# Kernel optimization log

Measured on AMD Instinct MI355X. Metric: run time of the kernel, lower is better.

## Reference

```python
"""Two interleaved layers of a hybrid diffusion / flow-matching backbone with the context treated as an un-noised prefix of the same trunk.

Layer i uses token mixer (i mod 2): mixer 0 = grouped FNet-style 2-D Fourier mixing, mixer 1 = 2-D neighbourhood attention over the latent grid with a learned per-head relative-position bias. Every mixer is followed by a dense SwiGLU FFN. Every sub-layer uses sandwich RMSNorm and adaLN modulation (shift / scale / gate from SiLU(cond) through a per-layer linear map); cond = c for latent tokens and the learned constant c_ctx for context tokens.

Inputs:
  x_prompt (BATCH, SEQ, D_MODEL)            context tokens of group (i)
  x_sample (DEC_BATCH, DEC_SEQ, D_MODEL)    noisy latent tokens of group (ii), flattened grid of width GRID_W
  c        (DEC_BATCH, D_MODEL)             conditioning vectors of group (ii)
  cache_k  (DEC_BATCH, N_NA_LAYERS, PAST_LEN, N_HEADS, HEAD_DIM)  cached context keys of each neighbourhood-attention layer
  cache_v  (DEC_BATCH, N_NA_LAYERS, PAST_LEN, N_HEADS, HEAD_DIM)  cached context values
  c_ctx    (D_MODEL,)                       learned context modulation vector
  weights (stacked per layer / per mixer-layer).
Outputs (tuple):
  y_prompt    (BATCH, SEQ, D_MODEL)
  y_sample    (DEC_BATCH, DEC_SEQ, D_MODEL)
  new_cache_k (BATCH, N_NA_LAYERS, SEQ, N_HEADS, HEAD_DIM)
  new_cache_v (BATCH, N_NA_LAYERS, SEQ, N_HEADS, HEAD_DIM)
"""
import jax, jax.numpy as jnp
from jax import lax

D_MODEL = 1024
BATCH = 32
SEQ = 256
DEPTH = 2
DEC_BATCH = 2
DEC_SEQ = 2048
PAST_LEN = 512

GRID_W = 64
N_MIXERS = 2
N_HEADS = 16
HEAD_DIM = D_MODEL // N_HEADS
N_FOURIER_GROUPS = 4
FOURIER_GROUP = D_MODEL // N_FOURIER_GROUPS
WIN_ROWS_MAX = 8
WIN_COLS = 16
D_FF = -(-8 * D_MODEL // (3 * 256)) * 256
N_FOURIER_LAYERS = (DEPTH + N_MIXERS - 1) // N_MIXERS
N_NA_LAYERS = DEPTH // N_MIXERS
N_NORMS = 4
EPS = 1e-6
Q_BLOCK = 128
NEG_INF = -1e30


def _rmsnorm(x, g):
    xf = x.astype(jnp.float32)
    y = xf * lax.rsqrt(jnp.mean(xf * xf, axis=-1, keepdims=True) + EPS)
    return (y * g.astype(jnp.float32)).astype(x.dtype)


def _modulation(cond, w, b):
    m = jax.nn.silu(cond) @ w + b
    return jnp.split(m[:, None, :], 6, axis=-1)


def _fourier_mix(h, w_out):
    b, s, d = h.shape
    hg = h.astype(jnp.float32).reshape(b, s, N_FOURIER_GROUPS, FOURIER_GROUP)
    f = jnp.fft.fft2(hg, axes=(1, 3)).real
    return f.reshape(b, s, d).astype(h.dtype) @ w_out


def _qkv(h, w_qkv):
    b, s, _ = h.shape
    q, k, v = jnp.split(h @ w_qkv, 3, axis=-1)
    sh = (b, s, N_HEADS, HEAD_DIM)
    return q.reshape(sh), k.reshape(sh), v.reshape(sh)


def _dense_attn(q, k, v):
    b, s, h, dh = q.shape
    scale = dh ** -0.5
    qb = q.reshape(b, s // Q_BLOCK, Q_BLOCK, h, dh).transpose(1, 0, 2, 3, 4)

    def one_block(qi):
        sc = jnp.einsum('bqhd,bkhd->bhqk', qi, k).astype(jnp.float32) * scale
        p = jax.nn.softmax(sc, axis=-1)
        return jnp.einsum('bhqk,bkhd->bqhd', p.astype(v.dtype), v)

    out = lax.map(one_block, qb)
    return out.transpose(1, 0, 2, 3, 4).reshape(b, s, h, dh)


def _na_latent(q, k, v, ck, cv, rpb):
    b, s, h, dh = q.shape
    rows = s // GRID_W
    kr = min(WIN_ROWS_MAX, rows)
    scale = dh ** -0.5
    qg = q.reshape(b, rows, GRID_W, h, dh)
    kg = k.reshape(b, rows, GRID_W, h, dh)
    vg = v.reshape(b, rows, GRID_W, h, dh)
    r = jnp.arange(rows)
    rs = jnp.clip(r - kr // 2, 0, rows - kr)
    row_idx = rs[:, None] + jnp.arange(kr)[None, :]
    kb = kg[:, row_idx]
    vb = vg[:, row_idx]
    col = jnp.arange(GRID_W)
    cs = jnp.clip(col - WIN_COLS // 2, 0, GRID_W - WIN_COLS)
    col_mask = (col[None, :] >= cs[:, None]) & (col[None, :] < cs[:, None] + WIN_COLS)
    dr = row_idx - r[:, None]
    dc = jnp.clip(col[None, :] - col[:, None], -(WIN_COLS - 1), WIN_COLS - 1)
    bias = rpb[:, dr[:, None, :, None] + (WIN_ROWS_MAX - 1), dc[None, :, None, :] + (WIN_COLS - 1)]
    bias = jnp.where(col_mask[None, None, :, None, :], bias.astype(jnp.float32), NEG_INF)
    s_loc = jnp.einsum('brqhd,brikhd->bhrqik', qg, kb).astype(jnp.float32) * scale + bias[None]
    s_loc = s_loc.reshape(b, h, rows, GRID_W, kr * GRID_W)
    s_ctx = jnp.einsum('brqhd,bnhd->bhrqn', qg, ck).astype(jnp.float32) * scale
    p = jax.nn.softmax(jnp.concatenate([s_loc, s_ctx], axis=-1), axis=-1)
    p_loc = p[..., :kr * GRID_W].reshape(b, h, rows, GRID_W, kr, GRID_W).astype(v.dtype)
    p_ctx = p[..., kr * GRID_W:].astype(v.dtype)
    out = (jnp.einsum('bhrqik,brikhd->brqhd', p_loc, vb)
           + jnp.einsum('bhrqn,bnhd->brqhd', p_ctx, cv))
    return out.reshape(b, s, h, dh)


def _swiglu(h, w_gate, w_up, w_down):
    return (jax.nn.silu(h @ w_gate) * (h @ w_up)) @ w_down


def setup_inputs(seed: int = 0) -> dict:
    key = jax.random.key(seed)
    ks = jax.random.split(key, 16)
    f32 = jnp.float32
    n = lambda k, shape, s: (jax.random.normal(k, shape, f32) * s)
    return {
        "x_prompt": n(ks[0], (BATCH, SEQ, D_MODEL), 1.0),
        "x_sample": n(ks[1], (DEC_BATCH, DEC_SEQ, D_MODEL), 1.0),
        "c": n(ks[2], (DEC_BATCH, D_MODEL), 1.0),
        "cache_k": n(ks[3], (DEC_BATCH, N_NA_LAYERS, PAST_LEN, N_HEADS, HEAD_DIM), 1.0),
        "cache_v": n(ks[4], (DEC_BATCH, N_NA_LAYERS, PAST_LEN, N_HEADS, HEAD_DIM), 1.0),
        "c_ctx": n(ks[5], (D_MODEL,), 1.0),
        "ada_w": n(ks[6], (DEPTH, D_MODEL, 6 * D_MODEL), 0.5 * D_MODEL ** -0.5),
        "ada_b": n(ks[7], (DEPTH, 6 * D_MODEL), 0.02),
        "norm_g": 1.0 + n(ks[8], (DEPTH, N_NORMS, D_MODEL), 0.01),
        "fourier_w_out": n(ks[9], (N_FOURIER_LAYERS, D_MODEL, D_MODEL), D_MODEL ** -0.5),
        "na_w_qkv": n(ks[10], (N_NA_LAYERS, D_MODEL, 3 * D_MODEL), D_MODEL ** -0.5),
        "na_rpb": n(ks[11], (N_NA_LAYERS, N_HEADS, 2 * WIN_ROWS_MAX - 1, 2 * WIN_COLS - 1), 0.1),
        "na_w_out": n(ks[12], (N_NA_LAYERS, D_MODEL, D_MODEL), D_MODEL ** -0.5),
        "ffn_w_gate": n(ks[13], (DEPTH, D_MODEL, D_FF), D_MODEL ** -0.5),
        "ffn_w_up": n(ks[14], (DEPTH, D_MODEL, D_FF), D_MODEL ** -0.5),
        "ffn_w_down": n(ks[15], (DEPTH, D_FF, D_MODEL), D_FF ** -0.5),
    }


def reference(x_prompt, x_sample, c, cache_k, cache_v, c_ctx, ada_w, ada_b, norm_g,
              fourier_w_out, na_w_qkv, na_rpb, na_w_out, ffn_w_gate, ffn_w_up, ffn_w_down):
    xp, xs = x_prompt, x_sample
    new_k, new_v = [], []
    for i in range(DEPTH):
        g = norm_g[i]
        sh_mp, sc_mp, gt_mp, sh_fp, sc_fp, gt_fp = _modulation(c_ctx[None, :], ada_w[i], ada_b[i])
        sh_ms, sc_ms, gt_ms, sh_fs, sc_fs, gt_fs = _modulation(c, ada_w[i], ada_b[i])
        hp = _rmsnorm(xp, g[0]) * (1.0 + sc_mp) + sh_mp
        hs = _rmsnorm(xs, g[0]) * (1.0 + sc_ms) + sh_ms
        j = i // N_MIXERS
        if i % N_MIXERS == 0:
            mp = _fourier_mix(hp, fourier_w_out[j])
            ms = _fourier_mix(hs, fourier_w_out[j])
        else:
            qp, kp, vp = _qkv(hp, na_w_qkv[j])
            new_k.append(kp)
            new_v.append(vp)
            op = _dense_attn(qp, kp, vp)
            mp = op.reshape(xp.shape) @ na_w_out[j]
            qs, ks_, vs = _qkv(hs, na_w_qkv[j])
            os_ = _na_latent(qs, ks_, vs, cache_k[:, j], cache_v[:, j], na_rpb[j])
            ms = os_.reshape(xs.shape) @ na_w_out[j]
        xp = xp + gt_mp * _rmsnorm(mp, g[1])
        xs = xs + gt_ms * _rmsnorm(ms, g[1])
        fp = _rmsnorm(xp, g[2]) * (1.0 + sc_fp) + sh_fp
        fs = _rmsnorm(xs, g[2]) * (1.0 + sc_fs) + sh_fs
        xp = xp + gt_fp * _rmsnorm(_swiglu(fp, ffn_w_gate[i], ffn_w_up[i], ffn_w_down[i]), g[3])
        xs = xs + gt_fs * _rmsnorm(_swiglu(fs, ffn_w_gate[i], ffn_w_up[i], ffn_w_down[i]), g[3])
    new_cache_k = jnp.stack(new_k, axis=1)
    new_cache_v = jnp.stack(new_v, axis=1)
    return (xp, xs, new_cache_k, new_cache_v)
```

## Files before the change

kernel.hip:

```cpp
#include <hip/hip_runtime.h>
#include <hip/hip_cooperative_groups.h>
#include <cstdio>
#include <cstdint>
namespace cg = cooperative_groups;

#ifndef MK_N_LAUNCHES
#define MK_N_LAUNCHES 1
#endif

#define LAS __attribute__((address_space(3)))
typedef unsigned short bf16_t;
typedef short bf16x8 __attribute__((ext_vector_type(8)));
typedef float f32x2 __attribute__((ext_vector_type(2)));
typedef float f32x4 __attribute__((ext_vector_type(4)));
typedef float f32x16 __attribute__((ext_vector_type(16)));
typedef unsigned u32x2 __attribute__((ext_vector_type(2)));
typedef unsigned u32x4 __attribute__((ext_vector_type(4)));
typedef __bf16 bf16x2_t __attribute__((ext_vector_type(2)));

constexpr int D = 1024, NP = 8192, NS = 4096, M = NP + NS, SP = 256, SS = 2048, FF = 2816, NH = 16, HD = 64;
constexpr int NPHASE = 16;
constexpr size_t MiB = 1u << 20;
constexpr size_t WS_MOD = 0, WS_CSCH = 256 * 1024, WS_TP = 512 * 1024, WS_KC = 1 * MiB, WS_VCT = 3 * MiB, WS_WF = 5 * MiB, WS_WQKV = 7 * MiB,
                 WS_WO = 13 * MiB, WS_WGU = 15 * MiB, WS_WD = 37 * MiB, WS_H = 48 * MiB, WS_MP = 72 * MiB, WS_U = 96 * MiB, WS_R = 162 * MiB;
constexpr size_t WS_YTP = WS_U, WS_YTS = WS_U + 32 * MiB;
constexpr size_t WS_TS = WS_R, WS_F = WS_R + 16 * MiB;
constexpr size_t WS_Q = WS_R, WS_K = WS_R + 24 * MiB, WS_VT = WS_R + 48 * MiB, WS_END = WS_R + 72 * MiB;
constexpr size_t OUT_X = 0, OUT_CK = (size_t)M * D, OUT_CV = OUT_CK + (size_t)NP * D;

struct Params {
    const float* in[16];
    float* out; unsigned char* ws;
    int ph_lo, ph_hi;
};

__device__ __forceinline__ unsigned pk2(float lo, float hi) { f32x2 v = {lo, hi}; bf16x2_t b = __builtin_convertvector(v, bf16x2_t); return __builtin_bit_cast(unsigned, b); }
__device__ __forceinline__ float bf_lo(unsigned w) { return __uint_as_float(w << 16); }
__device__ __forceinline__ float bf_hi(unsigned w) { return __uint_as_float(w & 0xffff0000u); }
__device__ __forceinline__ float wave_sum(float v) {
#pragma unroll
    for (int o = 1; o < 64; o <<= 1) v += __shfl_xor(v, o);
    return v;
}

namespace pg8 {
constexpr int BM = 256, BK = 64, HALF = 128, HTB = HALF * BK * 2, STAGE_BYTES = 8 * HTB;
__device__ __forceinline__ int lds_byte(int r, int c) { const int st = (r >> 4) * 2 + (c >> 5), rr = r & 15, cc = c & 31, ob = rr * 64 + cc * 2; return st * 1024 + (ob ^ (((ob >> 9) & 1) << 5)); }
__device__ __forceinline__ void stage_rc(int b, int& R, int& C) { const int st = b / 1024, sb = b % 1024, swz = sb ^ (((sb >> 9) & 1) << 5); R = (st >> 1) * 16 + swz / 64; C = (st & 1) * 32 + (swz % 64) / 2; }
__device__ __forceinline__ int perm32(int rho) { const int n = rho >> 4, i = rho & 15; return 8 * (i >> 2) + 4 * n + (i & 3); }

struct UnitDesc { const char* A; const char* B; bf16_t* out; int ldc; int aux; };

__device__ __forceinline__ void tile_order(int L, int nM, int nN, int& pm, int& pn) {
    const int nwg = nM * nN; int wgid = L;
    { const int q = nwg / 8, r = nwg % 8, xcd = wgid % 8, off = wgid / 8; wgid = (xcd < r ? xcd * (q + 1) : r * (q + 1) + (xcd - r) * q) + off; }
    const int nig = 8 * nN, gid = wgid / nig, fm = gid * 8, gsz = (nM - fm) < 8 ? (nM - fm) : 8;
    pm = fm + ((wgid % nig) % gsz); pn = (wgid % nig) / gsz;
}

template <class Epi, class Sched, bool ALIGN_EPI>
__device__ __forceinline__ void gemm_phase(LAS unsigned char* lds, const int lda, const int ldb, const int K, const Sched& S, const Epi& E) {
    const int tid = threadIdx.x, wid = __builtin_amdgcn_readfirstlane(tid >> 6), lane = tid & 63, wr = wid >> 2, wc = wid & 3, fr = lane & 15, fq = lane >> 4;
    const int nt = K / BK;
    unsigned voffA[2], voffB[2];
#pragma unroll
    for (int i = 0; i < 2; ++i) { int R, C; stage_rc(tid * 16 + i * 8192, R, C); const int Rb = (R & ~31) + perm32(R & 31);
        voffA[i] = (unsigned)(R * lda + C) * 2u; voffB[i] = (unsigned)(Rb * ldb + C) * 2u; }
    const size_t kstep = (size_t)(BK * 2);
    const size_t hstepA = (size_t)HALF * lda * 2, hstepB = (size_t)HALF * ldb * 2;
    const unsigned ldsw = (unsigned)wid * 1024u;
    const int aoff = lds_byte(wr * 64 + fr, fq * 8), boff = lds_byte(wc * 32 + fr, fq * 8);
#define PG8_SA(b, h) (((b) * 2 + (h)) * HTB)
#define PG8_SB(b, h) ((4 + (b) * 2 + (h)) * HTB)
#define PG8_STAGE(bufoff, gbase, voff) do { _Pragma("unroll") for (int _i = 0; _i < 2; ++_i) \
        __builtin_amdgcn_global_load_lds((const unsigned*)((const char*)(gbase) + (voff)[_i]), (LAS unsigned*)(lds + (bufoff) + ldsw + _i * 8192), 16, 0, 0); } while (0)
#define PG8_LDA(dst, b, h) do { _Pragma("unroll") for (int m = 0; m < 4; ++m) _Pragma("unroll") for (int k = 0; k < 2; ++k) dst[m][k] = *(const LAS bf16x8*)(lds + PG8_SA(b, h) + aoff + m * 2048 + k * 1024); } while (0)
#define PG8_LDB(dst, b, h) do { _Pragma("unroll") for (int n = 0; n < 2; ++n) _Pragma("unroll") for (int k = 0; k < 2; ++k) dst[n][k] = *(const LAS bf16x8*)(lds + PG8_SB(b, h) + boff + n * 2048 + k * 1024); } while (0)
#define PG8_MMA(ai, bj, At, Bt) do { __builtin_amdgcn_s_setprio(1); _Pragma("unroll") for (int m = 0; m < 4; ++m) _Pragma("unroll") for (int n = 0; n < 2; ++n) _Pragma("unroll") for (int k = 0; k < 2; ++k) \
        acc[ai][bj][m][n] = __builtin_amdgcn_mfma_f32_16x16x32_bf16(Bt[n][k], At[m][k], acc[ai][bj][m][n], 0, 0, 0); __builtin_amdgcn_s_setprio(0); } while (0)
#define PG8_WAIT_V(n) asm volatile("s_waitcnt vmcnt(" #n ")" ::: "memory")
#define PG8_WAIT_L(n) asm volatile("s_waitcnt lgkmcnt(" #n ")" ::: "memory")
#define PG8_BAR __builtin_amdgcn_s_barrier()
#define PG8_SCHED __builtin_amdgcn_sched_barrier(0)
    UnitDesc cur, nxt; int ui = 0;
    if (!S.next(0, cur)) return;
    f32x4 acc[2][2][4][2];
#pragma unroll
    for (int a = 0; a < 2; ++a)
#pragma unroll
        for (int b = 0; b < 2; ++b)
#pragma unroll
            for (int m = 0; m < 4; ++m)
#pragma unroll
                for (int n = 0; n < 2; ++n) acc[a][b][m][n] = (f32x4){0.f, 0.f, 0.f, 0.f};
    bf16x8 At[4][2], B0[2][2], B1[2][2];
    const char* cA = cur.A; const char* cB = cur.B;
    PG8_STAGE(PG8_SB(0, 0), cB, voffB); PG8_STAGE(PG8_SB(0, 1), cB + hstepB, voffB); PG8_STAGE(PG8_SA(0, 0), cA, voffA); PG8_STAGE(PG8_SA(0, 1), cA + hstepA, voffA);
    if (wr == 1) PG8_BAR;
    PG8_WAIT_V(2); PG8_BAR;
    PG8_STAGE(PG8_SB(1, 0), cB + kstep, voffB); PG8_STAGE(PG8_SA(1, 0), cA + kstep, voffA); PG8_STAGE(PG8_SB(1, 1), cB + hstepB + kstep, voffB);
    PG8_WAIT_V(6); PG8_BAR;
    for (;;) {
        const bool has_next = S.next(ui + 1, nxt);
        const char* nA = has_next ? nxt.A : cA; const char* nB = has_next ? nxt.B : cB;
#pragma unroll 1
        for (int t = 0; t < nt; t += 2) {
            const bool last = (t == nt - 2);
            const char* a1 = cA + (size_t)(t + 1) * kstep;
            const char* a2 = last ? nA : cA + (size_t)(t + 2) * kstep; const char* b2 = last ? nB : cB + (size_t)(t + 2) * kstep;
            const char* a3 = a2 + kstep; const char* b3 = b2 + kstep;
            PG8_LDB(B0, 0, 0); PG8_LDB(B1, 0, 1); PG8_SCHED; PG8_LDA(At, 0, 0); PG8_STAGE(PG8_SA(1, 1), a1 + hstepA, voffA);
            PG8_WAIT_V(8); PG8_WAIT_L(0); PG8_BAR; PG8_MMA(0, 0, At, B0); PG8_MMA(0, 1, At, B1); PG8_BAR; PG8_SCHED;
            PG8_LDA(At, 0, 1); PG8_STAGE(PG8_SB(0, 0), b2, voffB); PG8_STAGE(PG8_SB(0, 1), b2 + hstepB, voffB); PG8_STAGE(PG8_SA(0, 0), a2, voffA);
            PG8_WAIT_V(8); PG8_WAIT_L(0); PG8_BAR; PG8_MMA(1, 0, At, B0); PG8_MMA(1, 1, At, B1); PG8_BAR; PG8_SCHED;
            PG8_LDB(B0, 1, 0); PG8_LDB(B1, 1, 1); PG8_SCHED; PG8_LDA(At, 1, 0); PG8_STAGE(PG8_SA(0, 1), a2 + hstepA, voffA);
            PG8_WAIT_V(8); PG8_WAIT_L(0); PG8_BAR; PG8_MMA(0, 0, At, B0); PG8_MMA(0, 1, At, B1); PG8_BAR; PG8_SCHED;
            PG8_LDA(At, 1, 1); PG8_STAGE(PG8_SB(1, 0), b3, voffB); PG8_STAGE(PG8_SB(1, 1), b3 + hstepB, voffB); PG8_STAGE(PG8_SA(1, 0), a3, voffA);
            PG8_WAIT_V(8); PG8_WAIT_L(0); PG8_BAR; PG8_MMA(1, 0, At, B0); PG8_MMA(1, 1, At, B1); PG8_BAR; PG8_SCHED;
        }
        if constexpr (ALIGN_EPI) { if (wr == 0) PG8_BAR; }
        E(acc, cur, wr, wc, fr, fq);
        if (!has_next) break;
#pragma unroll
        for (int a = 0; a < 2; ++a)
#pragma unroll
            for (int b = 0; b < 2; ++b)
#pragma unroll
                for (int m = 0; m < 4; ++m)
#pragma unroll
                    for (int n = 0; n < 2; ++n) acc[a][b][m][n] = (f32x4){0.f, 0.f, 0.f, 0.f};
        cur = nxt; cA = nA; cB = nB; ++ui;
        if constexpr (ALIGN_EPI) { if (wr == 1) PG8_BAR; }
    }
    PG8_WAIT_V(0);
    if constexpr (!ALIGN_EPI) { if (wr == 0) PG8_BAR; }
    PG8_BAR;
#undef PG8_SA
#undef PG8_SB
#undef PG8_STAGE
#undef PG8_LDA
#undef PG8_LDB
#undef PG8_MMA
#undef PG8_WAIT_V
#undef PG8_WAIT_L
#undef PG8_BAR
#undef PG8_SCHED
}

struct EpiStore {
    __device__ __forceinline__ void operator()(const f32x4 (&acc)[2][2][4][2], const UnitDesc& u, int wr, int wc, int fr, int fq) const {
#pragma unroll
        for (int ai = 0; ai < 2; ++ai)
#pragma unroll
            for (int m = 0; m < 4; ++m) { bf16_t* rowp = u.out + (size_t)(ai * HALF + wr * 64 + m * 16 + fr) * u.ldc + wc * 32 + 8 * fq;
#pragma unroll
                for (int bj = 0; bj < 2; ++bj) { const f32x4 v0 = acc[ai][bj][m][0], v1 = acc[ai][bj][m][1];
                    u32x4 w; w.x = pk2(v0[0], v0[1]); w.y = pk2(v0[2], v0[3]); w.z = pk2(v1[0], v1[1]); w.w = pk2(v1[2], v1[3]);
                    *(u32x4*)(rowp + bj * HALF) = w; } }
    }
};
__device__ __forceinline__ float swiglu1(float g, float u) { return g * u * __builtin_amdgcn_rcpf(1.0f + __builtin_amdgcn_exp2f(-1.4426950408889634f * g)); }
struct EpiSwiGLU {
    __device__ __forceinline__ void operator()(const f32x4 (&acc)[2][2][4][2], const UnitDesc& u, int wr, int wc, int fr, int fq) const {
#pragma unroll
        for (int ai = 0; ai < 2; ++ai)
#pragma unroll
            for (int m = 0; m < 4; ++m) { bf16_t* rowp = u.out + (size_t)(ai * HALF + wr * 64 + m * 16 + fr) * u.ldc + wc * 32 + 8 * fq;
                const f32x4 g0 = acc[ai][0][m][0], g1 = acc[ai][0][m][1], u0 = acc[ai][1][m][0], u1 = acc[ai][1][m][1];
                u32x4 w; w.x = pk2(swiglu1(g0[0], u0[0]), swiglu1(g0[1], u0[1])); w.y = pk2(swiglu1(g0[2], u0[2]), swiglu1(g0[3], u0[3]));
                w.z = pk2(swiglu1(g1[0], u1[0]), swiglu1(g1[1], u1[1])); w.w = pk2(swiglu1(g1[2], u1[2]), swiglu1(g1[3], u1[3]));
                *(u32x4*)rowp = w; }
    }
};
struct EpiQKV {
    bf16_t* Q; bf16_t* Kb; bf16_t* VT; float* ck; float* cv;
// ... 116 lines not shown
            if (r < I_F) { W = p.in[9]; N = D; ldt = D; WT = (bf16_t*)(ws + WS_WF); }
            else if ((r -= I_F) < I_QKV) { W = p.in[10]; N = 3 * D; ldt = D; WT = (bf16_t*)(ws + WS_WQKV); }
            else if ((r -= I_QKV) < I_O) { W = p.in[12]; N = D; ldt = D; WT = (bf16_t*)(ws + WS_WO); }
            else if ((r -= I_O) < 2 * I_G) { const int l = r / I_G; r -= l * I_G; W = p.in[13] + (size_t)l * D * FF; N = FF; ldt = D; WT = (bf16_t*)(ws + WS_WGU) + (size_t)l * 2 * FF * D; mode = 1; }
            else if ((r -= 2 * I_G) < 2 * I_G) { const int l = r / I_G; r -= l * I_G; W = p.in[14] + (size_t)l * D * FF; N = FF; ldt = D; WT = (bf16_t*)(ws + WS_WGU) + (size_t)l * 2 * FF * D; mode = 2; }
            else if ((r -= 2 * I_G) < 2 * I_D) { const int l = r / I_D; r -= l * I_D; W = p.in[15] + (size_t)l * FF * D; N = D; ldt = FF; WT = (bf16_t*)(ws + WS_WD) + (size_t)l * D * FF; }
            else { r -= 2 * I_D; const int b = r / I_CV; r -= b * I_CV; W = p.in[4] + (size_t)b * 512 * D; N = D; ldt = 512; WT = (bf16_t*)(ws + WS_VCT) + (size_t)b * D * 512; }
            const int nblk = N / 32, kb = r / nblk, nb = r % nblk, n0 = nb * 32;
            int dst = n0; if (mode) dst = (n0 >> 7) * 256 + (n0 & 127) + (mode == 2 ? 128 : 0);
            transpose_item(W, N, WT, ldt, dst, scr, kb * 64, n0, lane);
        }
    }
    {
        const int gt = bx * 512 + tid, GT = G * 512;
        for (int i = gt; i < 2 * 512 * D / 8; i += GT) { const f32x4 a = ((const f32x4*)p.in[3])[2 * i], b = ((const f32x4*)p.in[3])[2 * i + 1];
            u32x4 o; o.x = pk2(a[0], a[1]); o.y = pk2(a[2], a[3]); o.z = pk2(b[0], b[1]); o.w = pk2(b[2], b[3]); ((u32x4*)(ws + WS_KC))[i] = o; }
        for (int i = gt; i < 512 * 256 / 8; i += GT) { const int row = i >> 5, c0 = (i & 31) * 8, cs = row >> 8, m = row & 255; float v[8];
#pragma unroll
            for (int j = 0; j < 8; ++j) { const float a = (float)((m * (c0 + j)) & 255) * (1.0f / 128.0f); v[j] = cs ? sinpif(a) : cospif(a); }
            u32x4 o; o.x = pk2(v[0], v[1]); o.y = pk2(v[2], v[3]); o.z = pk2(v[4], v[5]); o.w = pk2(v[6], v[7]); ((u32x4*)(ws + WS_CSCH))[i] = o; }
        for (int i = gt; i < 256 * 512 / 8; i += GT) { const int k = i >> 6, c0 = (i & 63) * 8; float v[8];
#pragma unroll
            for (int j = 0; j < 8; ++j) { const int kk = c0 + j, s = kk & 255; const float a = (float)((k * s) & 255) * (1.0f / 128.0f); v[j] = kk < 256 ? cospif(a) : -sinpif(a); }
            u32x4 o; o.x = pk2(v[0], v[1]); o.y = pk2(v[2], v[3]); o.z = pk2(v[4], v[5]); o.w = pk2(v[6], v[7]); ((u32x4*)(ws + WS_TP))[i] = o; }
        for (int i = gt; i < 2048 * 4096 / 8; i += GT) { const int k = i >> 9, c0 = (i & 511) * 8; float v[8];
#pragma unroll
            for (int j = 0; j < 8; ++j) { const int kk = c0 + j, s = kk & 2047; const float a = (float)((k * s) & 2047) * (1.0f / 1024.0f); v[j] = kk < 2048 ? cospif(a) : -sinpif(a); }
            u32x4 o; o.x = pk2(v[0], v[1]); o.y = pk2(v[2], v[3]); o.z = pk2(v[4], v[5]); o.w = pk2(v[6], v[7]); ((u32x4*)(ws + WS_TS))[i] = o; }
    }
}

template <bool HAS_MP, bool HAS_NEXT>
__device__ __forceinline__ void row_phase(const float* xin_p, const float* xin_s, const bf16_t* mp, float* Xout, bf16_t* Hout,
                                          const float* gate, const float* gA, const float* gB, const float* sc, const float* sh) {
    const int tid = threadIdx.x, lane = tid & 63, gw = blockIdx.x * 8 + (tid >> 6), NGW = gridDim.x * 8;
    for (int row = gw; row < M; row += NGW) {
        const int cond = row < NP ? 0 : (row < NP + SS ? 1 : 2);
        const float* xr = row < NP ? xin_p + (size_t)row * D : xin_s + (size_t)(row - NP) * D;
        f32x4 v[4];
#pragma unroll
        for (int j = 0; j < 4; ++j) v[j] = *(const f32x4*)(xr + 4 * lane + 256 * j);
        if constexpr (HAS_MP) {
            f32x4 mv[4]; float s = 0.f;
#pragma unroll
            for (int j = 0; j < 4; ++j) { const u32x2 w = *(const u32x2*)(mp + (size_t)row * D + 4 * lane + 256 * j);
                mv[j] = (f32x4){bf_lo(w.x), bf_hi(w.x), bf_lo(w.y), bf_hi(w.y)}; s += (mv[j][0] * mv[j][0] + mv[j][1] * mv[j][1]) + (mv[j][2] * mv[j][2] + mv[j][3] * mv[j][3]); }
            const float rstd = 1.0f / sqrtf(wave_sum(s) * (1.0f / D) + 1e-6f);
#pragma unroll
            for (int j = 0; j < 4; ++j) { const f32x4 gt = *(const f32x4*)(gate + cond * 6144 + 4 * lane + 256 * j), ga = *(const f32x4*)(gA + 4 * lane + 256 * j);
                v[j] = v[j] + gt * (mv[j] * rstd * ga);
                *(f32x4*)(Xout + (size_t)row * D + 4 * lane + 256 * j) = v[j]; }
        }
        if constexpr (HAS_NEXT) {
            float s = 0.f;
#pragma unroll
            for (int j = 0; j < 4; ++j) s += (v[j][0] * v[j][0] + v[j][1] * v[j][1]) + (v[j][2] * v[j][2] + v[j][3] * v[j][3]);
            const float rstd = 1.0f / sqrtf(wave_sum(s) * (1.0f / D) + 1e-6f);
#pragma unroll
            for (int j = 0; j < 4; ++j) { const int col = 4 * lane + 256 * j;
                const f32x4 gb = *(const f32x4*)(gB + col), s1 = *(const f32x4*)(sc + cond * 6144 + col), s0 = *(const f32x4*)(sh + cond * 6144 + col);
                const f32x4 h = (v[j] * rstd * gb) * (1.0f + s1) + s0;
                u32x2 w; w.x = pk2(h[0], h[1]); w.y = pk2(h[2], h[3]); *(u32x2*)(Hout + (size_t)row * D + col) = w; }
        }
    }
}

__device__ __forceinline__ void attn_phase(const Params& p, LAS unsigned char* lds) {
    const int tid = threadIdx.x, lane = tid & 63, wave = __builtin_amdgcn_readfirstlane(tid >> 6), r = lane & 31, hh = lane >> 5;
    unsigned char* ws = p.ws;
    const bf16_t* Qb = (const bf16_t*)(ws + WS_Q); const bf16_t* Kb = (const bf16_t*)(ws + WS_K); const bf16_t* VT = (const bf16_t*)(ws + WS_VT);
    const bf16_t* Kc = (const bf16_t*)(ws + WS_KC); const bf16_t* VcT = (const bf16_t*)(ws + WS_VCT);
    bf16_t* Ob = (bf16_t*)(ws + WS_Q);
    LAS unsigned char* Kl = lds; LAS unsigned char* Vl = lds + 9216; LAS float* Bl = (LAS float*)(lds + 18432 + 512);
    const int srow = tid >> 3, sch = tid & 7, krho = (srow & ~12) | ((srow & 4) << 1) | ((srow & 8) >> 1);
    const float c2 = 0.125f * 1.4426950408889634f;
    for (int unit = blockIdx.x; unit < 768; unit += gridDim.x) {
        const bool is_na = unit < 256;
        int b, h, qtok, nt, jmin = 0, nloc = 0, rq = 0, half = 0, ktok0;
        if (is_na) { b = unit >> 7; h = (unit >> 3) & 15; const int r0 = (unit & 7) * 4; rq = r0 + (wave >> 1); half = wave & 1;
            jmin = min(max(r0 - 4, 0), 24); const int jmax = min(max(r0 - 1, 0), 24) + 7; nloc = jmax - jmin + 1; nt = nloc + 8;
            qtok = NP + b * SS + rq * 64 + half * 32 + r; ktok0 = NP + b * SS; }
        else { const int u2 = unit - 256; b = u2 >> 4; h = u2 & 15; nt = 4; qtok = b * SP + wave * 32 + r; ktok0 = b * SP; }
        const int rs = min(max(rq - 4, 0), 24);
        __syncthreads();
        if (is_na) { for (int i = tid; i < 15 * 32; i += 512) { const int rr = i >> 5, x = i & 31; Bl[i] = x < 31 ? p.in[11][(h * 15 + rr) * 31 + x] * 1.4426950408889634f : 0.f; } }
        bf16x8 qf[4];
#pragma unroll
        for (int d0 = 0; d0 < 4; ++d0) qf[d0] = *(const bf16x8*)(Qb + (size_t)qtok * D + h * HD + d0 * 16 + hh * 8);
        f32x16 o0, o1;
#pragma unroll
        for (int i = 0; i < 16; ++i) { o0[i] = 0.f; o1[i] = 0.f; }
        float m_run = -1e30f, l_run = 0.f;
        u32x4 kreg, vreg;
#define ATT_LOAD(t) do { const int t_ = (t); const bf16_t* kp; const bf16_t* vp; \
            if (is_na && t_ >= nloc) { const int key0 = (t_ - nloc) * 64; kp = Kc + ((size_t)(b * 512 + key0 + srow)) * D + h * HD + sch * 8; vp = VcT + ((size_t)(b * D + h * HD + srow)) * 512 + key0 + sch * 8; } \
            else { const int tok0 = ktok0 + (is_na ? (jmin + t_) * 64 : t_ * 64); kp = Kb + (size_t)(tok0 + srow) * D + h * HD + sch * 8; vp = VT + (size_t)(h * HD + srow) * M + tok0 + sch * 8; } \
            kreg = *(const u32x4*)kp; vreg = *(const u32x4*)vp; } while (0)
        ATT_LOAD(0);
        for (int t = 0; t < nt; ++t) {
            __syncthreads();
            *(LAS u32x4*)(Kl + krho * 144 + sch * 16) = kreg; *(LAS u32x4*)(Vl + srow * 144 + sch * 16) = vreg;
            __syncthreads();
            if (t + 1 < nt) ATT_LOAD(t + 1);
            const bool local = is_na && t < nloc; const int j = jmin + t;
            if (local && (j < rs || j >= rs + 8)) continue;
            f32x16 p0, p1;
#pragma unroll
            for (int i = 0; i < 16; ++i) { p0[i] = 0.f; p1[i] = 0.f; }
#pragma unroll
            for (int d0 = 0; d0 < 4; ++d0) { const bf16x8 a0 = *(const LAS bf16x8*)(Kl + r * 144 + d0 * 32 + hh * 16), a1 = *(const LAS bf16x8*)(Kl + (32 + r) * 144 + d0 * 32 + hh * 16);
                p0 = __builtin_amdgcn_mfma_f32_32x32x16_bf16(a0, qf[d0], p0, 0, 0, 0); p1 = __builtin_amdgcn_mfma_f32_32x32x16_bf16(a1, qf[d0], p1, 0, 0, 0); }
            if (local) {
                const int qc = half * 32 + r, cs = min(max(qc - 8, 0), 48);
                const LAS float* bp = Bl + (j - rq + 7) * 32 + 8 * hh - qc + 15;
#pragma unroll
                for (int i = 0; i < 16; ++i) { const int kc = 16 * (i >> 3) + (i & 7);
                    const float b0 = bp[kc], b1 = bp[kc + 32];
                    const bool v0 = (unsigned)(kc + 8 * hh - cs) < 16u, v1 = (unsigned)(kc + 32 + 8 * hh - cs) < 16u;
                    p0[i] = v0 ? p0[i] * c2 + b0 : -1e30f; p1[i] = v1 ? p1[i] * c2 + b1 : -1e30f; }
            } else {
#pragma unroll
                for (int i = 0; i < 16; ++i) { p0[i] *= c2; p1[i] *= c2; }
            }
            float mt = fmaxf(p0[0], p1[0]);
#pragma unroll
            for (int i = 1; i < 16; ++i) mt = fmaxf(mt, fmaxf(p0[i], p1[i]));
            mt = fmaxf(mt, __shfl_xor(mt, 32));
            const float m_new = fmaxf(m_run, mt), alpha = __builtin_amdgcn_exp2f(m_run - m_new);
            m_run = m_new;
            float ls = 0.f;
#pragma unroll
            for (int i = 0; i < 16; ++i) { p0[i] = __builtin_amdgcn_exp2f(p0[i] - m_new); p1[i] = __builtin_amdgcn_exp2f(p1[i] - m_new); ls += p0[i] + p1[i]; }
            l_run = l_run * alpha + ls;
#pragma unroll
            for (int i = 0; i < 16; ++i) { o0[i] *= alpha; o1[i] *= alpha; }
            bf16x8 pa[4];
#pragma unroll
            for (int s = 0; s < 2; ++s) { u32x4 w; w.x = pk2(p0[8 * s], p0[8 * s + 1]); w.y = pk2(p0[8 * s + 2], p0[8 * s + 3]); w.z = pk2(p0[8 * s + 4], p0[8 * s + 5]); w.w = pk2(p0[8 * s + 6], p0[8 * s + 7]); pa[s] = __builtin_bit_cast(bf16x8, w);
                u32x4 w2; w2.x = pk2(p1[8 * s], p1[8 * s + 1]); w2.y = pk2(p1[8 * s + 2], p1[8 * s + 3]); w2.z = pk2(p1[8 * s + 4], p1[8 * s + 5]); w2.w = pk2(p1[8 * s + 6], p1[8 * s + 7]); pa[2 + s] = __builtin_bit_cast(bf16x8, w2); }
#pragma unroll
            for (int s = 0; s < 4; ++s) { const bf16x8 v0 = *(const LAS bf16x8*)(Vl + r * 144 + s * 32 + hh * 16), v1 = *(const LAS bf16x8*)(Vl + (32 + r) * 144 + s * 32 + hh * 16);
                o0 = __builtin_amdgcn_mfma_f32_32x32x16_bf16(v0, pa[s], o0, 0, 0, 0); o1 = __builtin_amdgcn_mfma_f32_32x32x16_bf16(v1, pa[s], o1, 0, 0, 0); }
        }
#undef ATT_LOAD
        const float inv = 1.0f / (l_run + __shfl_xor(l_run, 32));
        bf16_t* orow = Ob + (size_t)qtok * D + h * HD + 4 * hh;
#pragma unroll
        for (int g = 0; g < 4; ++g) { u32x2 w; w.x = pk2(o0[4 * g] * inv, o0[4 * g + 1] * inv); w.y = pk2(o0[4 * g + 2] * inv, o0[4 * g + 3] * inv); *(u32x2*)(orow + 8 * g) = w;
            u32x2 w2; w2.x = pk2(o1[4 * g] * inv, o1[4 * g + 1] * inv); w2.y = pk2(o1[4 * g + 2] * inv, o1[4 * g + 3] * inv); *(u32x2*)(orow + 32 + 8 * g) = w2; }
    }
    __syncthreads();
}

__global__ void __launch_bounds__(512, 2) mega_fwd(Params p) {
    extern __shared__ __attribute__((aligned(16))) unsigned char lds_raw[];
    LAS unsigned char* lds = (LAS unsigned char*)lds_raw;
    unsigned char* ws = p.ws;
    const int G = gridDim.x, c = blockIdx.x, lo = p.ph_lo, hi = p.ph_hi;
    const float* mod = (const float*)(ws + WS_MOD);
    const float* norm_g = p.in[8];
    bf16_t* H = (bf16_t*)(ws + WS_H); bf16_t* MPb = (bf16_t*)(ws + WS_MP); bf16_t* U = (bf16_t*)(ws + WS_U);
    float* X = p.out + OUT_X;
#ifndef PH_MASK
#define PH_MASK 0xffff
#endif
#define IN(k) (((PH_MASK >> (k)) & 1) && lo <= (k) && (k) < hi)
#define SEAM(k) do { if ((k) + 1 < hi) cg::this_grid().sync(); } while (0)

    if (IN(0)) { phase_prologue(p, lds); SEAM(0); }
    if (IN(1)) {
        row_phase<false, true>(p.in[0], p.in[1], nullptr, nullptr, H, nullptr, nullptr, norm_g, mod + 1 * D, mod + 0 * D);
        SEAM(1);
    }
    if (IN(2)) {
        pg8::ChDftSched S{G, c, (const char*)(ws + WS_CSCH), (const char*)H, (bf16_t*)(ws + WS_YTP), (bf16_t*)(ws + WS_YTS)};
        pg8::gemm_phase<pg8::EpiStore, pg8::ChDftSched, true>(lds, 256, D, 256, S, pg8::EpiStore{});
        SEAM(2);
    }
    if (IN(3)) {
        { pg8::SeqSSched S{c, (const char*)(ws + WS_TS), (const char*)(ws + WS_YTS), (bf16_t*)(ws + WS_F)};
          pg8::gemm_phase<pg8::EpiStore, pg8::SeqSSched, true>(lds, 4096, 4096, 4096, S, pg8::EpiStore{}); }
        { pg8::SeqPSched S{G, c, (const char*)(ws + WS_TP), (const char*)(ws + WS_YTP), (bf16_t*)(ws + WS_F)};
          pg8::gemm_phase<pg8::EpiStore, pg8::SeqPSched, true>(lds, 512, 512, 512, S, pg8::EpiStore{}); }
        SEAM(3);
    }
    if (IN(4)) {
        pg8::GSched S{48, 4, G, c, (const char*)(ws + WS_F), (size_t)256 * D * 2, (const char*)(ws + WS_WF), (size_t)256 * D * 2, MPb, (size_t)256 * D, 256, D};
        pg8::gemm_phase<pg8::EpiStore, pg8::GSched, true>(lds, D, D, D, S, pg8::EpiStore{});
        SEAM(4);
    }
    if (IN(5)) {
        row_phase<true, true>(p.in[0], p.in[1], MPb, X, H, mod + 2 * D, norm_g + 1 * D, norm_g + 2 * D, mod + 4 * D, mod + 3 * D);
        SEAM(5);
    }
    if (IN(6)) {
        pg8::GSched S{48, 22, G, c, (const char*)H, (size_t)256 * D * 2, (const char*)(ws + WS_WGU), (size_t)256 * D * 2, U, (size_t)256 * FF, 128, FF};
        pg8::gemm_phase<pg8::EpiSwiGLU, pg8::GSched, true>(lds, D, D, D, S, pg8::EpiSwiGLU{});
        SEAM(6);
    }
    if (IN(7)) {
        pg8::GSched S{48, 4, G, c, (const char*)U, (size_t)256 * FF * 2, (const char*)(ws + WS_WD), (size_t)256 * FF * 2, MPb, (size_t)256 * D, 256, D};
        pg8::gemm_phase<pg8::EpiStore, pg8::GSched, true>(lds, FF, FF, FF, S, pg8::EpiStore{});
        SEAM(7);
    }
    if (IN(8)) {
        row_phase<true, true>(X, X + (size_t)NP * D, MPb, X, H, mod + 5 * D, norm_g + 3 * D, norm_g + 4 * D, mod + 3 * 6144 + 1 * D, mod + 3 * 6144 + 0 * D);
        SEAM(8);
    }
    if (IN(9)) {
        pg8::GSched S{48, 12, G, c, (const char*)H, (size_t)256 * D * 2, (const char*)(ws + WS_WQKV), (size_t)256 * D * 2, nullptr, 0, 0, D};
        pg8::EpiQKV E{(bf16_t*)(ws + WS_Q), (bf16_t*)(ws + WS_K), (bf16_t*)(ws + WS_VT), p.out + OUT_CK, p.out + OUT_CV};
        pg8::gemm_phase<pg8::EpiQKV, pg8::GSched, true>(lds, D, D, D, S, E);
        SEAM(9);
    }
    if (IN(10)) { attn_phase(p, lds); SEAM(10); }
    if (IN(11)) {
        pg8::GSched S{48, 4, G, c, (const char*)(ws + WS_Q), (size_t)256 * D * 2, (const char*)(ws + WS_WO), (size_t)256 * D * 2, MPb, (size_t)256 * D, 256, D};
        pg8::gemm_phase<pg8::EpiStore, pg8::GSched, true>(lds, D, D, D, S, pg8::EpiStore{});
        SEAM(11);
    }
    if (IN(12)) {
        row_phase<true, true>(X, X + (size_t)NP * D, MPb, X, H, mod + 3 * 6144 + 2 * D, norm_g + 5 * D, norm_g + 6 * D, mod + 3 * 6144 + 4 * D, mod + 3 * 6144 + 3 * D);
        SEAM(12);
    }
    if (IN(13)) {
        pg8::GSched S{48, 22, G, c, (const char*)H, (size_t)256 * D * 2, (const char*)(ws + WS_WGU) + (size_t)2 * FF * D * 2, (size_t)256 * D * 2, U, (size_t)256 * FF, 128, FF};
        pg8::gemm_phase<pg8::EpiSwiGLU, pg8::GSched, true>(lds, D, D, D, S, pg8::EpiSwiGLU{});
        SEAM(13);
    }
    if (IN(14)) {
        pg8::GSched S{48, 4, G, c, (const char*)U, (size_t)256 * FF * 2, (const char*)(ws + WS_WD) + (size_t)D * FF * 2, (size_t)256 * FF * 2, MPb, (size_t)256 * D, 256, D};
        pg8::gemm_phase<pg8::EpiStore, pg8::GSched, true>(lds, FF, FF, FF, S, pg8::EpiStore{});
        SEAM(14);
    }
    if (IN(15)) {
        row_phase<true, false>(X, X + (size_t)NP * D, MPb, X, nullptr, mod + 3 * 6144 + 5 * D, norm_g + 7 * D, nullptr, nullptr, nullptr);
    }
#undef IN
#undef SEAM
}

constexpr int LDS_BYTES = 147456;
extern "C" void kernel_launch(void* const* d_in, const int* in_sizes, int n_in, void* d_out, int out_size, void* d_ws, size_t ws_size, hipStream_t stream) {
    static int grid = 0;
    if (grid == 0) {
        int dev = 0, cus = 0, per_cu = 0;
        hipGetDevice(&dev);
        hipDeviceGetAttribute(&cus, hipDeviceAttributeMultiprocessorCount, dev);
        if (hipFuncSetAttribute((const void*)mega_fwd, hipFuncAttributeMaxDynamicSharedMemorySize, LDS_BYTES) != hipSuccess) fprintf(stderr, "kernel_launch: hipFuncSetAttribute failed\n");
        if (hipOccupancyMaxActiveBlocksPerMultiprocessor(&per_cu, (const void*)mega_fwd, 512, LDS_BYTES) != hipSuccess || per_cu < 1) { fprintf(stderr, "kernel_launch: occupancy query says %d\n", per_cu); per_cu = 1; }
        (void)hipGetLastError();
        grid = cus * 1;
        if (n_in != 16 || ws_size < WS_END) { fprintf(stderr, "kernel_launch: unexpected n_in %d / ws %zu\n", n_in, ws_size); }
    }
    Params p{};
    for (int i = 0; i < 16; ++i) p.in[i] = (const float*)d_in[i];
    p.out = (float*)d_out; p.ws = (unsigned char*)d_ws;
    if (MK_N_LAUNCHES == 1) {
        p.ph_lo = 0; p.ph_hi = NPHASE;
        void* args[] = {&p};
        hipError_t e = hipLaunchCooperativeKernel((const void*)mega_fwd, dim3(grid), dim3(512), args, LDS_BYTES, stream);
        if (e != hipSuccess) fprintf(stderr, "cooperative launch failed: %s (grid %d)\n", hipGetErrorString(e), grid);
    } else {
        for (int k = 0; k < NPHASE; ++k) { p.ph_lo = k; p.ph_hi = k + 1; hipLaunchKernelGGL(mega_fwd, dim3(grid), dim3(512), LDS_BYTES, stream, p); }
    }
}
```

Baseline: 1.322 ms.

## Replace cooperative grid sync with hierarchical per-XCD atomic barrier

Replaces cg::this_grid().sync() between phases with a custom two-level barrier. Blocks first arrive on a per-XCD counter, then one leader per XCD arrives on a top-level counter, and waiters spin with s_sleep and a timeout escape. The aim is to cut grid-wide barrier latency by keeping most atomic traffic inside each XCD. It adds a memset of the control region before every launch, plus PROBE_REP and PROBE_SYNC2 macros for timing experiments that are off by default. The timeout escape could let a block pass a barrier early if spinning runs long, which would be a correctness risk.

```diff
diff --git a/kernel.hip b/kernel.hip
--- a/kernel.hip
+++ b/kernel.hip
@@ -21,6 +21,7 @@
 constexpr int D = 1024, NP = 8192, NS = 4096, M = NP + NS, SP = 256, SS = 2048, FF = 2816, NH = 16, HD = 64;
 constexpr int NPHASE = 16;
 constexpr size_t MiB = 1u << 20;
+constexpr size_t WS_CTL = 160 * 1024, CTL_BYTES = 16 * 1024;
 constexpr size_t WS_MOD = 0, WS_CSCH = 256 * 1024, WS_TP = 512 * 1024, WS_KC = 1 * MiB, WS_VCT = 3 * MiB, WS_WF = 5 * MiB, WS_WQKV = 7 * MiB,
                  WS_WO = 13 * MiB, WS_WGU = 15 * MiB, WS_WD = 37 * MiB, WS_H = 48 * MiB, WS_MP = 72 * MiB, WS_U = 96 * MiB, WS_R = 162 * MiB;
 constexpr size_t WS_YTP = WS_U, WS_YTS = WS_U + 32 * MiB;
@@ -443,6 +444,68 @@
     __syncthreads();
 }
 
+
+#define XB_TMO      128
+#define XB_XCNT(j)  (256  + 64 * (j))
+#define XB_XSUB(j)  (1280 + 64 * (j))
+#define XB_XGEN(j)  (2304 + 64 * (j))
+#define XB_TOP      3328
+#define XB_TOPGEN   3392
+#define XCD_BAR_WORDS 3456
+#define XB_SPIN_CAP (1u << 18)
+__device__ __forceinline__ unsigned xb_ld(unsigned* p)              { return __hip_atomic_load(p, __ATOMIC_RELAXED, __HIP_MEMORY_SCOPE_AGENT); }
+__device__ __forceinline__ unsigned xb_add(unsigned* p, unsigned v) { return __hip_atomic_fetch_add(p, v, __ATOMIC_RELAXED, __HIP_MEMORY_SCOPE_AGENT); }
+__device__ __forceinline__ unsigned xb_xcc_id() { return (unsigned)__builtin_amdgcn_s_getreg((3 << 11) | 20) & 0xFu; }
+#define XB_SPIN(cond, bar) do { unsigned _sp = 0; while (cond) { __builtin_amdgcn_s_sleep(1); \
+    if ((++_sp & 255u) == 0u) { if (xb_ld(&(bar)[XB_TMO])) break; if (_sp > XB_SPIN_CAP) { atomicAdd(&(bar)[XB_TMO], 1u); break; } } } } while (0)
+struct XcdBarrier { unsigned* bar; unsigned x; volatile LAS unsigned* st; };
+__device__ __forceinline__ XcdBarrier xcd_barrier_post(unsigned* bar, volatile LAS unsigned* st) {
+    XcdBarrier b; b.bar = bar; b.x = xb_xcc_id(); b.st = st;
+    if (threadIdx.x == 0) (void)xb_add(&bar[XB_XCNT(b.x)], 1u);
+    return b;
+}
+__device__ __forceinline__ void xcd_barrier_complete(unsigned* bar, unsigned x, unsigned& nloc, unsigned& nx) {
+    const unsigned G = gridDim.x * gridDim.y * gridDim.z;
+    unsigned sum, cnt, mine, sp = 0u;
+    for (;;) {
+        sum = 0u; cnt = 0u; mine = 0u;
+#pragma unroll
+        for (unsigned j = 0; j < 16; ++j) { const unsigned c = xb_ld(&bar[XB_XCNT(j)]); sum += c; cnt += (c > 0u) ? 1u : 0u; mine = (j == x) ? c : mine; }
+        if (sum == G) break;
+        __builtin_amdgcn_s_sleep(1);
+        if ((++sp & 255u) == 0u) { if (xb_ld(&bar[XB_TMO])) break; if (sp > XB_SPIN_CAP) { atomicAdd(&bar[XB_TMO], 1u); break; } }
+    }
+    nloc = mine > 0u ? mine : 1u; nx = cnt > 0u ? cnt : 1u;
+}
+__device__ __forceinline__ void xcd_barrier(const XcdBarrier& b) {
+    asm volatile("s_waitcnt vmcnt(0)" ::: "memory");
+    __syncthreads();
+    if (threadIdx.x == 0) {
+        unsigned* bar = b.bar;
+        __builtin_amdgcn_s_waitcnt(0);
+        unsigned nloc = b.st[0], nx = b.st[1];
+        if (nloc == 0u) { xcd_barrier_complete(bar, b.x, nloc, nx); b.st[0] = nloc; b.st[1] = nx; }
+        const unsigned old = xb_add(&bar[XB_XSUB(b.x)], 1u);
+        const unsigned gen = old / nloc;
+        if (old + 1u == (gen + 1u) * nloc) {
+            __builtin_amdgcn_fence(__ATOMIC_RELEASE, "agent");
+            asm volatile("s_waitcnt vmcnt(0)" ::: "memory");
+            const unsigned og = xb_add(&bar[XB_TOP], 1u);
+            const unsigned tg = og / nx;
+            if (og + 1u == (tg + 1u) * nx) xb_add(&bar[XB_TOPGEN], 1u);
+            else XB_SPIN(xb_ld(&bar[XB_TOPGEN]) == tg, bar);
+            __builtin_amdgcn_fence(__ATOMIC_ACQUIRE, "agent");
+            xb_add(&bar[XB_XGEN(b.x)], 1u);
+            asm volatile("s_waitcnt vmcnt(0)" ::: "memory");
+        } else {
+            XB_SPIN(xb_ld(&bar[XB_XGEN(b.x)]) == gen, bar);
+            __builtin_amdgcn_fence(__ATOMIC_ACQUIRE, "agent");
+            asm volatile("s_waitcnt vmcnt(0)" ::: "memory");
+        }
+    }
+    __syncthreads();
+}
+
 __global__ void __launch_bounds__(512, 2) mega_fwd(Params p) {
     extern __shared__ __attribute__((aligned(16))) unsigned char lds_raw[];
     LAS unsigned char* lds = (LAS unsigned char*)lds_raw;
@@ -452,80 +515,93 @@
     const float* norm_g = p.in[8];
     bf16_t* H = (bf16_t*)(ws + WS_H); bf16_t* MPb = (bf16_t*)(ws + WS_MP); bf16_t* U = (bf16_t*)(ws + WS_U);
     float* X = p.out + OUT_X;
+    volatile LAS unsigned* MISC = (volatile LAS unsigned*)(lds + 131072 + 320);
+    if (threadIdx.x < 32) MISC[threadIdx.x] = 0u;
+    __syncthreads();
+    XcdBarrier bar; bar.bar = (unsigned*)(ws + WS_CTL); bar.x = 0; bar.st = nullptr;
+    if (hi - lo > 1) bar = xcd_barrier_post((unsigned*)(ws + WS_CTL), MISC + 8);
+    if (hi > 1000) cg::this_grid().sync();
 #ifndef PH_MASK
 #define PH_MASK 0xffff
 #endif
 #define IN(k) (((PH_MASK >> (k)) & 1) && lo <= (k) && (k) < hi)
-#define SEAM(k) do { if ((k) + 1 < hi) cg::this_grid().sync(); } while (0)
-
-    if (IN(0)) { phase_prologue(p, lds); SEAM(0); }
-    if (IN(1)) {
+#ifndef PROBE_REP
+#define PROBE_REP -1
+#endif
+#ifndef PROBE_SYNC2
+#define PROBE_SYNC2 0
+#endif
+#define REPS(k) for (int rep_ = 0; rep_ < ((k) == PROBE_REP ? 2 : 1); ++rep_)
+#define SEAM(k) do { if ((k) + 1 < hi) { xcd_barrier(bar); if (PROBE_SYNC2) xcd_barrier(bar); } } while (0)
+
+    if (IN(0)) { REPS(0) { phase_prologue(p, lds); } SEAM(0); }
+    if (IN(1)) { REPS(1) {
         row_phase<false, true>(p.in[0], p.in[1], nullptr, nullptr, H, nullptr, nullptr, norm_g, mod + 1 * D, mod + 0 * D);
-        SEAM(1);
-    }
-    if (IN(2)) {
+        } SEAM(1);
+    }
+    if (IN(2)) { REPS(2) {
         pg8::ChDftSched S{G, c, (const char*)(ws + WS_CSCH), (const char*)H, (bf16_t*)(ws + WS_YTP), (bf16_t*)(ws + WS_YTS)};
         pg8::gemm_phase<pg8::EpiStore, pg8::ChDftSched, true>(lds, 256, D, 256, S, pg8::EpiStore{});
-        SEAM(2);
-    }
-    if (IN(3)) {
+        } SEAM(2);
+    }
+    if (IN(3)) { REPS(3) {
         { pg8::SeqSSched S{c, (const char*)(ws + WS_TS), (const char*)(ws + WS_YTS), (bf16_t*)(ws + WS_F)};
           pg8::gemm_phase<pg8::EpiStore, pg8::SeqSSched, true>(lds, 4096, 4096, 4096, S, pg8::EpiStore{}); }
         { pg8::SeqPSched S{G, c, (const char*)(ws + WS_TP), (const char*)(ws + WS_YTP), (bf16_t*)(ws + WS_F)};
           pg8::gemm_phase<pg8::EpiStore, pg8::SeqPSched, true>(lds, 512, 512, 512, S, pg8::EpiStore{}); }
-        SEAM(3);
-    }
-    if (IN(4)) {
+        } SEAM(3);
+    }
+    if (IN(4)) { REPS(4) {
         pg8::GSched S{48, 4, G, c, (const char*)(ws + WS_F), (size_t)256 * D * 2, (const char*)(ws + WS_WF), (size_t)256 * D * 2, MPb, (size_t)256 * D, 256, D};
         pg8::gemm_phase<pg8::EpiStore, pg8::GSched, true>(lds, D, D, D, S, pg8::EpiStore{});
-        SEAM(4);
-    }
-    if (IN(5)) {
+        } SEAM(4);
+    }
+    if (IN(5)) { REPS(5) {
         row_phase<true, true>(p.in[0], p.in[1], MPb, X, H, mod + 2 * D, norm_g + 1 * D, norm_g + 2 * D, mod + 4 * D, mod + 3 * D);
-        SEAM(5);
-    }
-    if (IN(6)) {
+        } SEAM(5);
+    }
+    if (IN(6)) { REPS(6) {
         pg8::GSched S{48, 22, G, c, (const char*)H, (size_t)256 * D * 2, (const char*)(ws + WS_WGU), (size_t)256 * D * 2, U, (size_t)256 * FF, 128, FF};
         pg8::gemm_phase<pg8::EpiSwiGLU, pg8::GSched, true>(lds, D, D, D, S, pg8::EpiSwiGLU{});
-        SEAM(6);
-    }
-    if (IN(7)) {
+        } SEAM(6);
+    }
+    if (IN(7)) { REPS(7) {
         pg8::GSched S{48, 4, G, c, (const char*)U, (size_t)256 * FF * 2, (const char*)(ws + WS_WD), (size_t)256 * FF * 2, MPb, (size_t)256 * D, 256, D};
         pg8::gemm_phase<pg8::EpiStore, pg8::GSched, true>(lds, FF, FF, FF, S, pg8::EpiStore{});
-        SEAM(7);
-    }
-    if (IN(8)) {
+        } SEAM(7);
+    }
+    if (IN(8)) { REPS(8) {
         row_phase<true, true>(X, X + (size_t)NP * D, MPb, X, H, mod + 5 * D, norm_g + 3 * D, norm_g + 4 * D, mod + 3 * 6144 + 1 * D, mod + 3 * 6144 + 0 * D);
-        SEAM(8);
-    }
-    if (IN(9)) {
+        } SEAM(8);
+    }
+    if (IN(9)) { REPS(9) {
         pg8::GSched S{48, 12, G, c, (const char*)H, (size_t)256 * D * 2, (const char*)(ws + WS_WQKV), (size_t)256 * D * 2, nullptr, 0, 0, D};
         pg8::EpiQKV E{(bf16_t*)(ws + WS_Q), (bf16_t*)(ws + WS_K), (bf16_t*)(ws + WS_VT), p.out + OUT_CK, p.out + OUT_CV};
         pg8::gemm_phase<pg8::EpiQKV, pg8::GSched, true>(lds, D, D, D, S, E);
-        SEAM(9);
-    }
-    if (IN(10)) { attn_phase(p, lds); SEAM(10); }
-    if (IN(11)) {
+        } SEAM(9);
+    }
+    if (IN(10)) { REPS(10) { attn_phase(p, lds); } SEAM(10); }
+    if (IN(11)) { REPS(11) {
         pg8::GSched S{48, 4, G, c, (const char*)(ws + WS_Q), (size_t)256 * D * 2, (const char*)(ws + WS_WO), (size_t)256 * D * 2, MPb, (size_t)256 * D, 256, D};
         pg8::gemm_phase<pg8::EpiStore, pg8::GSched, true>(lds, D, D, D, S, pg8::EpiStore{});
-        SEAM(11);
-    }
-    if (IN(12)) {
+        } SEAM(11);
+    }
+    if (IN(12)) { REPS(12) {
         row_phase<true, true>(X, X + (size_t)NP * D, MPb, X, H, mod + 3 * 6144 + 2 * D, norm_g + 5 * D, norm_g + 6 * D, mod + 3 * 6144 + 4 * D, mod + 3 * 6144 + 3 * D);
-        SEAM(12);
-    }
-    if (IN(13)) {
+        } SEAM(12);
+    }
+    if (IN(13)) { REPS(13) {
         pg8::GSched S{48, 22, G, c, (const char*)H, (size_t)256 * D * 2, (const char*)(ws + WS_WGU) + (size_t)2 * FF * D * 2, (size_t)256 * D * 2, U, (size_t)256 * FF, 128, FF};
         pg8::gemm_phase<pg8::EpiSwiGLU, pg8::GSched, true>(lds, D, D, D, S, pg8::EpiSwiGLU{});
-        SEAM(13);
-    }
-    if (IN(14)) {
+        } SEAM(13);
+    }
+    if (IN(14)) { REPS(14) {
         pg8::GSched S{48, 4, G, c, (const char*)U, (size_t)256 * FF * 2, (const char*)(ws + WS_WD) + (size_t)D * FF * 2, (size_t)256 * FF * 2, MPb, (size_t)256 * D, 256, D};
         pg8::gemm_phase<pg8::EpiStore, pg8::GSched, true>(lds, FF, FF, FF, S, pg8::EpiStore{});
-        SEAM(14);
-    }
-    if (IN(15)) {
-        row_phase<true, false>(X, X + (size_t)NP * D, MPb, X, nullptr, mod + 3 * 6144 + 5 * D, norm_g + 7 * D, nullptr, nullptr, nullptr);
+        } SEAM(14);
+    }
+    if (IN(15)) { REPS(15) {
+        row_phase<true, false>(X, X + (size_t)NP * D, MPb, X, nullptr, mod + 3 * 6144 + 5 * D, norm_g + 7 * D, nullptr, nullptr, nullptr); }
     }
 #undef IN
 #undef SEAM
@@ -545,6 +621,7 @@
         if (n_in != 16 || ws_size < WS_END) { fprintf(stderr, "kernel_launch: unexpected n_in %d / ws %zu\n", n_in, ws_size); }
     }
     Params p{};
+    if (MK_N_LAUNCHES == 1) (void)hipMemsetAsync((unsigned char*)d_ws + WS_CTL, 0, CTL_BYTES, stream);
     for (int i = 0; i < 16; ++i) p.in[i] = (const float*)d_in[i];
     p.out = (float*)d_out; p.ws = (unsigned char*)d_ws;
     if (MK_N_LAUNCHES == 1) {
```

Result: faster. 1.063 ms (-19.6%).
